# Performance work log

Measured on AMD Instinct MI355X. Metric: run time of the kernel, lower is better.

Reference implementation:

```python
"""Hybrid decoder layer with parallel head groups (Hymba-style integration).

One pre-RMSNorm, one combined input projection whose columns are partitioned between
an MLA head group (DeepSeek-V3 multi-head latent attention, low-rank q / kv, decoupled
rotary key, QK-norm, causal softmax swept over 128-query blocks) and a Gated DeltaNet
head group (short causal conv on q/k/v, L2-normalised q/k, per-head decay, chunked
delta rule). Each group output is multiplied by a SiLU gate path of its own width;
groups are concatenated and mapped back to D_MODEL by one output projection.

Inputs : x (BATCH, SEQ, D_MODEL) float32, positions (BATCH, SEQ) int32, per-layer weights.
Output : (BATCH, SEQ, D_MODEL).
"""
import math
import jax, jax.numpy as jnp
from jax import lax
import numpy as np


D_MODEL = 2048
BATCH = 4
SEQ = 8192
DEPTH = 1

MLA_HEADS = 8
MLA_NOPE_DIM = 128
MLA_ROPE_DIM = 64
MLA_QK_DIM = MLA_NOPE_DIM + MLA_ROPE_DIM
MLA_V_DIM = 128
MLA_Q_LORA = 512
MLA_KV_LORA = 256
MLA_WIDTH = MLA_HEADS * MLA_V_DIM
GDN_HEADS = 8
GDN_K_DIM = 128
GDN_V_DIM = 128
GDN_WIDTH = GDN_HEADS * GDN_V_DIM
GDN_QKV = 2 * GDN_HEADS * GDN_K_DIM + GDN_WIDTH
CONV_WIDTH = 4
CHUNK = 64
D_MIX = MLA_WIDTH + GDN_WIDTH
ROPE_THETA = 10000.0
NORM_EPS = 1e-6
Q_BLOCK = 128
SPLIT_SIZES = (MLA_Q_LORA, MLA_KV_LORA, MLA_ROPE_DIM, MLA_WIDTH,
               GDN_HEADS * GDN_K_DIM, GDN_HEADS * GDN_K_DIM, GDN_WIDTH,
               GDN_HEADS, GDN_HEADS, GDN_WIDTH)
IN_COLS = sum(SPLIT_SIZES)


def rms_norm(x, gain):
    xf = x.astype(jnp.float32)
    y = xf * lax.rsqrt(jnp.mean(xf * xf, axis=-1, keepdims=True) + NORM_EPS)
    return (y * gain.astype(jnp.float32)).astype(x.dtype)


def l2_norm(x):
    xf = x.astype(jnp.float32)
    return xf * lax.rsqrt(jnp.sum(xf * xf, axis=-1, keepdims=True) + NORM_EPS)


def rope(x, positions):
    half = x.shape[-1] // 2
    inv_freq = jnp.power(ROPE_THETA, -jnp.arange(half, dtype=jnp.float32) / half)
    ang = positions.astype(jnp.float32)[..., None] * inv_freq
    cos = jnp.cos(ang)[:, :, None, :]
    sin = jnp.sin(ang)[:, :, None, :]
    xf = x.astype(jnp.float32)
    x1, x2 = xf[..., :half], xf[..., half:]
    return jnp.concatenate([x1 * cos - x2 * sin, x2 * cos + x1 * sin], axis=-1).astype(x.dtype)


def mla_branch(cq, ckv, k_rope, positions, q_a_gain, kv_a_gain, w_uq, w_ukv, q_gain, k_gain):
    B, S, _ = cq.shape
    q = (rms_norm(cq, q_a_gain) @ w_uq).reshape(B, S, MLA_HEADS, MLA_QK_DIM)
    kv = (rms_norm(ckv, kv_a_gain) @ w_ukv).reshape(B, S, MLA_HEADS, MLA_NOPE_DIM + MLA_V_DIM)
    k_nope, v = kv[..., :MLA_NOPE_DIM], kv[..., MLA_NOPE_DIM:]
    k_shared = jnp.broadcast_to(k_rope[:, :, None, :], (B, S, MLA_HEADS, MLA_ROPE_DIM))
    k = jnp.concatenate([k_nope, k_shared], axis=-1)
    q = rms_norm(q, q_gain)
    k = rms_norm(k, k_gain)
    q = jnp.concatenate([q[..., :MLA_NOPE_DIM], rope(q[..., MLA_NOPE_DIM:], positions)], axis=-1)
    k = jnp.concatenate([k[..., :MLA_NOPE_DIM], rope(k[..., MLA_NOPE_DIM:], positions)], axis=-1)
    q = q.transpose(0, 2, 1, 3)
    k = k.transpose(0, 2, 1, 3)
    v = v.transpose(0, 2, 1, 3)
    scale = MLA_QK_DIM ** -0.5
    key_idx = jnp.arange(S)

    def block(i):
        start = i * Q_BLOCK
        qb = lax.dynamic_slice_in_dim(q, start, Q_BLOCK, axis=2)
        s = jnp.einsum('bhqd,bhkd->bhqk', qb, k, preferred_element_type=jnp.float32) * scale
        q_idx = start + jnp.arange(Q_BLOCK)
        s = jnp.where(key_idx[None, :] <= q_idx[:, None], s, -jnp.inf)
        p = jax.nn.softmax(s, axis=-1).astype(v.dtype)
        return jnp.einsum('bhqk,bhkd->bqhd', p, v)

    o = lax.map(block, jnp.arange(S // Q_BLOCK))
    return o.transpose(1, 0, 2, 3, 4).reshape(B, S, MLA_WIDTH)


def causal_conv_silu(x, w):
    S = x.shape[1]
    xp = jnp.pad(x, ((0, 0), (CONV_WIDTH - 1, 0), (0, 0)))
    y = xp[:, 0:S, :] * w[0]
    for j in range(1, CONV_WIDTH):
        y = y + xp[:, j:j + S, :] * w[j]
    return jax.nn.silu(y)


def chunked_gated_delta(q, k, v, g, beta):
    B, S, H, Dk = q.shape
    Dv = v.shape[-1]
    N = S // CHUNK

    def to_chunks(t):
        return t.reshape(B, N, CHUNK, H, t.shape[-1]).transpose(0, 3, 1, 2, 4)

    q, k, v = to_chunks(q), to_chunks(k), to_chunks(v)
    g = g.reshape(B, N, CHUNK, H).transpose(0, 3, 1, 2)
    beta = beta.reshape(B, N, CHUNK, H).transpose(0, 3, 1, 2)
    gc = jnp.cumsum(g, axis=-1)
    idx = jnp.arange(CHUNK)
    lower_incl = idx[:, None] >= idx[None, :]
    strict = idx[:, None] > idx[None, :]
    diff = gc[..., :, None] - gc[..., None, :]
    decay = jnp.where(lower_incl, jnp.exp(jnp.where(lower_incl, diff, 0.0)), 0.0)
    k_beta = k * beta[..., None]
    v_beta = v * beta[..., None]
    L = jnp.where(strict, jnp.einsum('bhncd,bhnjd->bhncj', k_beta, k) * decay, 0.0)
    eye = jnp.eye(CHUNK, dtype=jnp.float32)
    rhs = jnp.concatenate([v_beta, k_beta * jnp.exp(gc)[..., None]], axis=-1)
    sol = lax.linalg.triangular_solve(eye + L, rhs, left_side=True, lower=True, unit_diagonal=True)
    u, w = sol[..., :Dv], sol[..., Dv:]
    attn_intra = jnp.einsum('bhncd,bhnjd->bhncj', q, k) * decay
    q_dec = q * jnp.exp(gc)[..., None]
    k_dec = k * jnp.exp(gc[..., -1:] - gc)[..., None]
    g_last = jnp.exp(gc[..., -1])

    def mv(t):
        return jnp.moveaxis(t, 2, 0)

    xs = (mv(u), mv(w), mv(q_dec), mv(k_dec), mv(attn_intra), jnp.moveaxis(g_last, 2, 0))

    def step(state, inp):
        u_c, w_c, qd, kd, a_c, gl = inp
        v_new = u_c - jnp.einsum('bhck,bhkv->bhcv', w_c, state)
        o = jnp.einsum('bhck,bhkv->bhcv', qd, state) + jnp.einsum('bhcj,bhjv->bhcv', a_c, v_new)
        state = state * gl[..., None, None] + jnp.einsum('bhck,bhcv->bhkv', kd, v_new)
        return state, o

    state0 = jnp.zeros((B, H, Dk, Dv), jnp.float32)
    _, o = lax.scan(step, state0, xs)
    return o.transpose(1, 0, 3, 2, 4).reshape(B, S, H, Dv)


def gdn_branch(gq, gk, gv, ga, gb, conv_w, a_log, dt_bias, out_gain):
    B, S, _ = gq.shape
    qkv = causal_conv_silu(jnp.concatenate([gq, gk, gv], axis=-1), conv_w)
    hk = GDN_HEADS * GDN_K_DIM
    q = qkv[..., :hk].reshape(B, S, GDN_HEADS, GDN_K_DIM)
    k = qkv[..., hk:2 * hk].reshape(B, S, GDN_HEADS, GDN_K_DIM)
    v = qkv[..., 2 * hk:].reshape(B, S, GDN_HEADS, GDN_V_DIM).astype(jnp.float32)
    q = l2_norm(q) * (GDN_K_DIM ** -0.5)
    k = l2_norm(k)
    g = -jnp.exp(a_log.astype(jnp.float32)) * jax.nn.softplus(ga.astype(jnp.float32) + dt_bias.astype(jnp.float32))
    beta = jax.nn.sigmoid(gb.astype(jnp.float32))
    o = chunked_gated_delta(q, k, v, g, beta)
    o = rms_norm(o, out_gain).astype(gq.dtype)
    return o.reshape(B, S, GDN_WIDTH)


def setup_inputs(seed: int = 0) -> dict:
    key = jax.random.key(seed)
    ks = jax.random.split(key, 16)
    f32 = jnp.float32

    def dense(k, shape, fan_in):
        return jax.random.normal(k, shape, f32) * fan_in ** -0.5

    def gain(k, shape):
        return 1.0 + 0.02 * jax.random.normal(k, shape, f32)

    x = jax.random.normal(ks[0], (BATCH, SEQ, D_MODEL), f32)
    positions = (jax.random.randint(ks[1], (BATCH, 1), 0, 1024, jnp.int32)
                 + jnp.arange(SEQ, dtype=jnp.int32)[None, :])
    dt = jnp.exp(jax.random.uniform(ks[11], (DEPTH, GDN_HEADS), f32,
                                    minval=math.log(1e-3), maxval=math.log(1e-1)))
    dt_bias = dt + jnp.log(-jnp.expm1(-dt))
    a_log = jnp.log(jax.random.uniform(ks[12], (DEPTH, GDN_HEADS), f32, minval=1.0, maxval=16.0))
    return {
        'x': x,
        'positions': positions,
        'norm_gain': gain(ks[2], (DEPTH, D_MODEL)),
        'w_in': dense(ks[3], (DEPTH, D_MODEL, IN_COLS), D_MODEL),
        'mla_q_a_gain': gain(ks[4], (DEPTH, MLA_Q_LORA)),
        'mla_kv_a_gain': gain(ks[5], (DEPTH, MLA_KV_LORA)),
        'w_uq': dense(ks[6], (DEPTH, MLA_Q_LORA, MLA_HEADS * MLA_QK_DIM), MLA_Q_LORA),
        'w_ukv': dense(ks[7], (DEPTH, MLA_KV_LORA, MLA_HEADS * (MLA_NOPE_DIM + MLA_V_DIM)), MLA_KV_LORA),
        'mla_q_norm_gain': gain(ks[8], (DEPTH, MLA_QK_DIM)),
        'mla_k_norm_gain': gain(ks[9], (DEPTH, MLA_QK_DIM)),
        'gdn_conv_w': dense(ks[10], (DEPTH, CONV_WIDTH, GDN_QKV), CONV_WIDTH),
        'gdn_a_log': a_log,
        'gdn_dt_bias': dt_bias,
        'gdn_out_norm_gain': gain(ks[13], (DEPTH, GDN_V_DIM)),
        'w_out': dense(ks[14], (DEPTH, D_MIX, D_MODEL), D_MIX),
    }


def reference(x, positions, norm_gain, w_in, mla_q_a_gain, mla_kv_a_gain, w_uq, w_ukv,
              mla_q_norm_gain, mla_k_norm_gain, gdn_conv_w, gdn_a_log, gdn_dt_bias,
              gdn_out_norm_gain, w_out):
    B, S, _ = x.shape
    split_idx = np.cumsum(SPLIT_SIZES)[:-1].tolist()
    h = x
    for layer in range(DEPTH):
        xn = rms_norm(h, norm_gain[layer])
        proj = xn @ w_in[layer]
        cq, ckv, k_rope, mla_gate, gq, gk, gv, ga, gb, gdn_gate = jnp.split(proj, split_idx, axis=-1)
        o_mla = mla_branch(cq, ckv, k_rope, positions, mla_q_a_gain[layer], mla_kv_a_gain[layer],
                           w_uq[layer], w_ukv[layer], mla_q_norm_gain[layer], mla_k_norm_gain[layer])
        o_mla = o_mla * jax.nn.silu(mla_gate)
        o_gdn = gdn_branch(gq, gk, gv, ga, gb, gdn_conv_w[layer], gdn_a_log[layer],
                           gdn_dt_bias[layer], gdn_out_norm_gain[layer])
        o_gdn = o_gdn * jax.nn.silu(gdn_gate)
        mixed = jnp.concatenate([o_mla, o_gdn], axis=-1)
        h = h + mixed @ w_out[layer]
    return h
```

## Files before the change

### kernel.hip

```cpp
#include <hip/hip_runtime.h>
#include <hip/hip_cooperative_groups.h>
#include <cstdio>
#include <cstdint>
namespace cg = cooperative_groups;

#ifndef MULTI_LAUNCH
#define MULTI_LAUNCH 0
#endif

typedef unsigned short bf16_t;
typedef short bf16x8 __attribute__((ext_vector_type(8)));
typedef float f32x16 __attribute__((ext_vector_type(16)));
typedef float f32x4 __attribute__((ext_vector_type(4)));
typedef unsigned u32x4 __attribute__((ext_vector_type(4)));
typedef unsigned u32x2 __attribute__((ext_vector_type(2)));
typedef __bf16 bf2_t __attribute__((ext_vector_type(2)));
typedef float f2_t __attribute__((ext_vector_type(2)));

#define DI __device__ __forceinline__
#define MFMA(a, b, c) __builtin_amdgcn_mfma_f32_32x32x16_bf16((a), (b), (c), 0, 0, 0)

constexpr int T_ = 32768;
constexpr int SEQ_ = 8192;
constexpr int DM = 2048;
constexpr int LDK = 2112;
constexpr int NPAD = 6144;
constexpr int LDPA = 2944;
constexpr int LDPB = 3072;
constexpr int C_KR = 768, C_GAB = 832, C_MG = 896, C_GG = 1920;
constexpr float EPS = 1e-6f;
constexpr float QSCALE = 0.07216878364870323f * 1.4426950408889634f;

constexpr size_t WS_CTRL = 0;
constexpr size_t WS_SSQ = 4096;
constexpr size_t WS_GAB = WS_SSQ + 2 * 131072;
constexpr size_t WS_GLAST = WS_GAB + (size_t)T_ * 16 * 4;
constexpr size_t WS_WIN = WS_GLAST + 16384;
constexpr size_t WS_WUQ = WS_WIN + (size_t)NPAD * LDK * 2;
constexpr size_t WS_WUKV = WS_WUQ + (size_t)1536 * 512 * 2;
constexpr size_t WS_WOUT = WS_WUKV + (size_t)2048 * 256 * 2;
constexpr size_t WS_PA = WS_WOUT + (size_t)2048 * LDK * 2;
constexpr size_t WS_PB = WS_PA + (size_t)T_ * LDPA * 2;
constexpr size_t WS_XN = WS_PB + (size_t)T_ * LDPB * 2;
constexpr size_t WS_Q = WS_XN + (size_t)T_ * LDK * 2;
constexpr size_t WS_K = WS_Q + (size_t)T_ * 8 * 192 * 2;
constexpr size_t WS_VT = WS_K + (size_t)T_ * 8 * 192 * 2;
constexpr size_t WS_QD = WS_VT + (size_t)T_ * 1024 * 2;
constexpr size_t WS_KDT = WS_QD + (size_t)T_ * 1024 * 2;
constexpr size_t WS_A = WS_KDT + (size_t)T_ * 1024 * 2;
constexpr size_t WS_END = WS_A + (size_t)4096 * 4096 * 2;
constexpr size_t WS_MIXED = WS_PB;
constexpr size_t WS_UT = WS_XN;
constexpr size_t WS_W = WS_XN + (size_t)T_ * 1024 * 2;

constexpr int SMEM_MAIN = 73728;
constexpr int HALF_LDS = SMEM_MAIN + 128;
constexpr int SMEM_BYTES = 2 * HALF_LDS + 64;

struct Params {
    const float* x; const int* pos; const float* norm_gain; const float* w_in; const float* q_a_gain; const float* kv_a_gain;
    const float* w_uq; const float* w_ukv; const float* q_gain; const float* k_gain; const float* conv_w; const float* a_log;
    const float* dt_bias; const float* out_gain; const float* w_out; float* out; unsigned char* ws;
    int wave_u;
    int vb, vg;
    int wave8;
};

DI unsigned pk2(float a, float b) { f2_t v = {a, b}; bf2_t r = __builtin_convertvector(v, bf2_t); return __builtin_bit_cast(unsigned, r); }
DI bf16_t f2bf(float a) { return (bf16_t)(pk2(a, 0.f) & 0xffffu); }
DI float bflo(unsigned u) { return __uint_as_float(u << 16); }
DI float bfhi(unsigned u) { return __uint_as_float(u & 0xffff0000u); }
DI float bf2f(bf16_t v) { return __uint_as_float(((unsigned)v) << 16); }
DI int crow(int e, int h) { return (e & 3) + 8 * (e >> 2) + 4 * h; }
DI float wave_sum(float v) {
#pragma unroll
    for (int o = 1; o < 64; o <<= 1) v += __shfl_xor(v, o);
    return v;
}
template <int S> DI bf16x8 pack8(const f32x16& x) {
    u32x4 p;
    p.x = pk2(x[8 * S + 0], x[8 * S + 1]); p.y = pk2(x[8 * S + 2], x[8 * S + 3]);
    p.z = pk2(x[8 * S + 4], x[8 * S + 5]); p.w = pk2(x[8 * S + 6], x[8 * S + 7]);
    return __builtin_bit_cast(bf16x8, p);
}
DI bf16x8 ld_frag_perm(const bf16_t* p) {
    u32x2 lo = *(const u32x2*)p; u32x2 hi = *(const u32x2*)(p + 8);
    u32x4 v = {lo.x, lo.y, hi.x, hi.y};
    return __builtin_bit_cast(bf16x8, v);
}
DI int fresh_tid(const Params& p) { int t = p.wave_u * 64 + (int)__builtin_amdgcn_mbcnt_hi(~0u, __builtin_amdgcn_mbcnt_lo(~0u, 0u)); asm volatile("" : "+v"(t)); return t; }
DI unsigned gb_ld(unsigned* q) { return __hip_atomic_load(q, __ATOMIC_RELAXED, __HIP_MEMORY_SCOPE_AGENT); }
DI unsigned gb_add(unsigned* q, unsigned v) { return __hip_atomic_fetch_add(q, v, __ATOMIC_RELAXED, __HIP_MEMORY_SCOPE_AGENT); }
DI void grid_barrier(const Params& p, unsigned round  ) {
    asm volatile("s_waitcnt vmcnt(0)" ::: "memory");
    __syncthreads();
    if (p.wave8 == 0 && (fresh_tid(p) & 63) == 0) {
        unsigned* bar = (unsigned*)(p.ws + WS_CTRL);
        __builtin_amdgcn_fence(__ATOMIC_RELEASE, "agent");
        asm volatile("s_waitcnt vmcnt(0)" ::: "memory");
        const unsigned g = blockIdx.x & 7, nloc = gridDim.x >> 3;
        const unsigned old = gb_add(bar + 128 + g * 32, 1u);
        if (old + 1u == round * nloc) {
            const unsigned og = gb_add(bar + 512, 1u);
            if (og + 1u == round * 8u) gb_add(bar + 640, 1u);
        }
        while (gb_ld(bar + 640) < round) __builtin_amdgcn_s_sleep(1);
        __builtin_amdgcn_fence(__ATOMIC_ACQUIRE, "agent");
        asm volatile("s_waitcnt vmcnt(0)" ::: "memory");
    }
    __syncthreads();
}
DI float silu_f(float y) { return y / (1.f + __expf(-y)); }
DI void zero_acc(f32x16& a) {
#pragma unroll
    for (int e = 0; e < 16; ++e) a[e] = 0.f;
}

DI int win_src_col(int n) {
    if (n < 832) return n;
    if (n < 848) return 4928 + (n - 832);
    if (n < 896) return -1;
    if (n < 1920) return 832 + (n - 896);
    if (n < 2944) return 4944 + (n - 1920);
    if (n < 6016) return 1856 + (n - 2944);
    return -1;
}
template <int MODE>
DI void transpose_tile(const float* __restrict__ W, int K, int Nsrc, bf16_t* __restrict__ WT, int ldo, const float* __restrict__ gain, int k0, int n0,
                       unsigned char* smem, int tid) {
    bf16_t* t = (bf16_t*)smem;
#pragma unroll 4
    for (int i = 0; i < 16; ++i) {
        const int e = tid + 256 * i, kk = e >> 6, nn = e & 63;
        const int src = MODE == 0 ? win_src_col(n0 + nn) : (n0 + nn);
        float v = src >= 0 ? W[(size_t)(k0 + kk) * Nsrc + src] : 0.f;
        if (gain) v *= gain[k0 + kk];
        t[nn * 66 + kk] = f2bf(v);
    }
    __syncthreads();
#pragma unroll
    for (int i = 0; i < 2; ++i) {
        const int c = tid + 256 * i, nn = c >> 3, kc = c & 7;
        const unsigned* s = (const unsigned*)(t + nn * 66 + kc * 8);
        u32x4 o = {s[0], s[1], s[2], s[3]};
        *(u32x4*)(WT + (size_t)(n0 + nn) * ldo + k0 + kc * 8) = o;
    }
    __syncthreads();
}

DI void phase0(const Params& p, unsigned char* smem) {
    const int tid = fresh_tid(p), b = p.vb, G = p.vg;
    float* ssq = (float*)(p.ws + WS_SSQ);
    for (int i = b * 256 + tid; i < 65536; i += G * 256) ssq[i] = 0.f;
    if (b == 0) { for (int i = tid; i < 1024; i += 256) if (i < 64 || i >= 96) ((unsigned*)(p.ws + WS_CTRL))[i] = 0u; }
    if (b == 1 && tid < 32) ((float*)(p.ws + WS_CTRL + 256))[tid] = powf(10000.f, -(float)tid / 32.f);
    constexpr int T_IN = 32 * 96, T_UQ = 8 * 24, T_UKV = 4 * 32, T_OUT = 32 * 32;
    for (int it = b; it < T_IN + T_UQ + T_UKV + T_OUT; it += G) {
        int r = it; const int tid = fresh_tid(p);
        if (r < T_IN) { transpose_tile<0>(p.w_in, 2048, 5968, (bf16_t*)(p.ws + WS_WIN), LDK, nullptr, (r / 96) * 64, (r % 96) * 64, smem, tid); continue; }
        r -= T_IN;
        if (r < T_UQ) { transpose_tile<1>(p.w_uq, 512, 1536, (bf16_t*)(p.ws + WS_WUQ), 512, p.q_a_gain, (r / 24) * 64, (r % 24) * 64, smem, tid); continue; }
        r -= T_UQ;
        if (r < T_UKV) { transpose_tile<1>(p.w_ukv, 256, 2048, (bf16_t*)(p.ws + WS_WUKV), 256, p.kv_a_gain, (r / 32) * 64, (r % 32) * 64, smem, tid); continue; }
        r -= T_UKV;
        transpose_tile<1>(p.w_out, 2048, 2048, (bf16_t*)(p.ws + WS_WOUT), LDK, nullptr, (r / 32) * 64, (r % 32) * 64, smem, tid);
    }
    const int lane = tid & 63, wave = tid >> 6;
    bf16_t* xn = (bf16_t*)(p.ws + WS_XN);
    for (int row = b * 4 + wave; row < T_; row += G * 8) {
        const int row2 = row + G * 4;
        const f32x4* xr = (const f32x4*)(p.x + (size_t)row * DM);
        const f32x4* xr2 = (const f32x4*)(p.x + (size_t)row2 * DM);
        f32x4 v[8], w[8]; float ss = 0.f, ss2 = 0.f;
#pragma unroll
        for (int i = 0; i < 8; ++i) { v[i] = __builtin_nontemporal_load(xr + lane + 64 * i); w[i] = __builtin_nontemporal_load(xr2 + lane + 64 * i); }
#pragma unroll
        for (int i = 0; i < 8; ++i) {
            ss += v[i].x * v[i].x + v[i].y * v[i].y + v[i].z * v[i].z + v[i].w * v[i].w;
            ss2 += w[i].x * w[i].x + w[i].y * w[i].y + w[i].z * w[i].z + w[i].w * w[i].w;
        }
        ss = wave_sum(ss); ss2 = wave_sum(ss2);
        const float rs = rsqrtf(ss * (1.f / DM) + EPS), rs2 = rsqrtf(ss2 * (1.f / DM) + EPS);
#pragma unroll
        for (int i = 0; i < 8; ++i) {
            const f32x4 g = ((const f32x4*)p.norm_gain)[lane + 64 * i];
            u32x2 o; o.x = pk2(v[i].x * rs * g.x, v[i].y * rs * g.y); o.y = pk2(v[i].z * rs * g.z, v[i].w * rs * g.w);
            *(u32x2*)(xn + (size_t)row * LDK + (lane + 64 * i) * 4) = o;
            u32x2 o2; o2.x = pk2(w[i].x * rs2 * g.x, w[i].y * rs2 * g.y); o2.y = pk2(w[i].z * rs2 * g.z, w[i].w * rs2 * g.w);
            *(u32x2*)(xn + (size_t)row2 * LDK + (lane + 64 * i) * 4) = o2;
        }
    }
}

template <int BM, int BN, int BK, int WAVES_M, int WAVES_N, int UNSWAP_FROM>
DI void gemm_mainloop(const int tid, const bf16_t* __restrict__ A, int lda, const bf16_t* __restrict__ Bt, int ldb, int K, unsigned char* smem,
                      f32x16 (&acc)[BM / WAVES_M / 32][BN / WAVES_N / 32]) {
    constexpr int WM = BM / WAVES_M / 32, WN = BN / WAVES_N / 32;
    constexpr int LS = BK + 8;
    constexpr int A_ST = BM * LS * 2, B_ST = BN * LS * 2, STAGE = A_ST + B_ST;
    constexpr int CPR = BK / 8, NA = BM * CPR / 256, NB = BN * CPR / 256;
    static_assert(2 * STAGE <= SMEM_MAIN, "LDS");
    const int lane = tid & 63, wave = tid >> 6, r = lane & 31, h = lane >> 5;
    const int wm = wave / WAVES_N, wn = wave % WAVES_N;
    u32x4 ra[NA], rb[NB];
#pragma unroll
    for (int i = 0; i < WM; ++i)
#pragma unroll
        for (int j = 0; j < WN; ++j) zero_acc(acc[i][j]);
    const int nk = K / BK;
#define G_LOAD(kt)                                                                                              \
    {                                                                                                           \
        _Pragma("unroll") for (int i = 0; i < NA; ++i) { const int c = tid + 256 * i, row = c / CPR, kc = c % CPR; \
            ra[i] = *(const u32x4*)(A + (size_t)row * lda + (kt) * BK + kc * 8); }                              \
        _Pragma("unroll") for (int i = 0; i < NB; ++i) { const int c = tid + 256 * i, row = c / CPR, kc = c % CPR; \
            rb[i] = *(const u32x4*)(Bt + (size_t)row * ldb + (kt) * BK + kc * 8); }                             \
    }
#define G_STORE(buf)                                                                                            \
    {                                                                                                           \
        unsigned char* sa_ = smem + (buf) * STAGE; unsigned char* sb_ = sa_ + A_ST;                             \
        _Pragma("unroll") for (int i = 0; i < NA; ++i) { const int c = tid + 256 * i, row = c / CPR, kc = c % CPR; \
            *(u32x4*)(sa_ + (row * LS + kc * 8) * 2) = ra[i]; }                                                 \
        _Pragma("unroll") for (int i = 0; i < NB; ++i) { const int c = tid + 256 * i, row = c / CPR, kc = c % CPR; \
            *(u32x4*)(sb_ + (row * LS + kc * 8) * 2) = rb[i]; }                                                 \
    }
    G_LOAD(0); G_STORE(0); __syncthreads();
    for (int kt = 0; kt < nk; ++kt) {
        const int buf = kt & 1;
        if (kt + 1 < nk) G_LOAD(kt + 1);
        const unsigned char* sa_ = smem + buf * STAGE; const unsigned char* sb_ = sa_ + A_ST;
#pragma unroll
        for (int ks = 0; ks < BK / 16; ++ks) {
            bf16x8 af[WM], bfr[WN];
#pragma unroll
            for (int i = 0; i < WM; ++i) af[i] = *(const bf16x8*)(sa_ + (((wm * WM + i) * 32 + r) * LS + ks * 16 + h * 8) * 2);
#pragma unroll
            for (int j = 0; j < WN; ++j) bfr[j] = *(const bf16x8*)(sb_ + (((wn * WN + j) * 32 + r) * LS + ks * 16 + h * 8) * 2);
#pragma unroll
            for (int i = 0; i < WM; ++i)
#pragma unroll
                for (int j = 0; j < WN; ++j) {
                    if (j < UNSWAP_FROM) acc[i][j] = MFMA(bfr[j], af[i], acc[i][j]);
                    else acc[i][j] = MFMA(af[i], bfr[j], acc[i][j]);
                }
        }
        if (kt + 1 < nk) G_STORE(buf ^ 1);
        __syncthreads();
    }
#undef G_LOAD
#undef G_STORE
}

typedef __attribute__((address_space(3))) unsigned lds_u32;
#define MFMA16(a, b, c) __builtin_amdgcn_mfma_f32_16x16x32_bf16((a), (b), (c), 0, 0, 0)
DI void gemm3_mainloop(const int wave8, const int lane, const bf16_t* __restrict__ A, int lda, const bf16_t* __restrict__ Bt, int ldb, int K,
                       unsigned char* smem, f32x4 (&acc)[8][4]) {
    constexpr int STAGE = 512 * 128, B_OFF = 256 * 128;
    const int fr = lane & 15, fq = lane >> 4, wm = wave8 >> 2, wn = wave8 & 3;
    const int t512 = wave8 * 64 + lane;
#pragma unroll
    for (int i = 0; i < 8; ++i)
#pragma unroll
        for (int j = 0; j < 4; ++j) acc[i][j] = (f32x4){0.f, 0.f, 0.f, 0.f};
    const int nk = K / 64;
    const int srow = t512 >> 3, ssc = (t512 & 7) ^ ((srow >> 1) & 7);
    const bf16_t* ga = A + (size_t)srow * lda + ssc * 8;
    const bf16_t* gb = Bt + (size_t)srow * ldb + ssc * 8;
    unsigned char* sdst = smem + wave8 * 1024;
#define G3_LDA(buf, kt, i) __builtin_amdgcn_global_load_lds((const unsigned*)(ga + (size_t)((i) * 64) * lda + (kt) * 64), (lds_u32*)(sdst + (buf) * STAGE + (i) * 8192), 16, 0, 0)
#define G3_LDB(buf, kt, i) __builtin_amdgcn_global_load_lds((const unsigned*)(gb + (size_t)((i) * 64) * ldb + (kt) * 64), (lds_u32*)(sdst + (buf) * STAGE + B_OFF + (i) * 8192), 16, 0, 0)
    const int sw = (fr >> 1) & 7;
#define G3_HALF(buf, nbuf, kn, hf)                                                                               \
    {                                                                                                            \
        const unsigned char* sa_ = smem + (buf) * STAGE; const unsigned char* sb_ = sa_ + B_OFF;                 \
        const int co = (((hf) * 4 + fq) ^ sw) * 16;                                                              \
        bf16x8 af[8], bfr[4];                                                                                    \
        _Pragma("unroll") for (int j = 0; j < 4; ++j) bfr[j] = *(const bf16x8*)(sb_ + (wn * 64 + j * 16 + fr) * 128 + co); \
        _Pragma("unroll") for (int i = 0; i < 8; ++i) af[i] = *(const bf16x8*)(sa_ + (wm * 128 + i * 16 + fr) * 128 + co); \
        _Pragma("unroll") for (int i = 0; i < 8; ++i) {                                                            \
            _Pragma("unroll") for (int j = 0; j < 4; ++j) acc[i][j] = MFMA16(bfr[j], af[i], acc[i][j]);            \
            if (i < 4) { if ((hf) == 0) { G3_LDA(nbuf, kn, i); } else { G3_LDB(nbuf, kn, i); } }                  \
        }                                                                                                        \
        __builtin_amdgcn_sched_group_barrier(0x100, 12, 0);                                                      \
        _Pragma("unroll") for (int q = 0; q < 4; ++q) { __builtin_amdgcn_sched_group_barrier(0x008, 4, 0); __builtin_amdgcn_sched_group_barrier(0x020, 1, 0); } \
        __builtin_amdgcn_sched_group_barrier(0x008, 16, 0);                                                      \
    }
#define G3_STEP(buf, nbuf, kt)                                                                                   \
    {                                                                                                            \
        const int kn_ = ((kt) + 1 < nk) ? (kt) + 1 : (kt);         \
        G3_HALF(buf, nbuf, kn_, 0); G3_HALF(buf, nbuf, kn_, 1);                                                   \
        asm volatile("s_waitcnt vmcnt(0)" ::: "memory");                                                         \
        __builtin_amdgcn_s_barrier();                                                                            \
    }
    asm volatile("s_waitcnt vmcnt(0)" ::: "memory");
    G3_LDA(0, 0, 0); G3_LDA(0, 0, 1); G3_LDA(0, 0, 2); G3_LDA(0, 0, 3); G3_LDB(0, 0, 0); G3_LDB(0, 0, 1); G3_LDB(0, 0, 2); G3_LDB(0, 0, 3);
    asm volatile("s_waitcnt vmcnt(0)" ::: "memory");
    __builtin_amdgcn_s_barrier();
    for (int kt = 0; kt < nk; kt += 2) { G3_STEP(0, 1, kt); G3_STEP(1, 0, kt + 1); }
#undef G3_STEP
#undef G3_HALF
#undef G3_LDA
#undef G3_LDB
}

template <typename F> DI void for_tiles3(int MT, int NT, F f) {
    const int b = blockIdx.x, G = gridDim.x, xcd = b & 7, slot = b >> 3, slots = G >> 3;
    const int nsn = NT / 4, nsm = MT / 8;
    for (int sidx = xcd; sidx < nsn * nsm; sidx += 8) {
        const int sm = sidx / nsn, sn = sidx % nsn;
        for (int tl = slot; tl < 32; tl += slots) f(sm * 8 + (tl & 7), sn * 4 + (tl >> 3));
    }
}

DI void phase1(const Params& p, unsigned char* smem) {
    const bf16_t* xn = (const bf16_t*)(p.ws + WS_XN);
    const bf16_t* wt = (const bf16_t*)(p.ws + WS_WIN);
    bf16_t* pa = (bf16_t*)(p.ws + WS_PA); bf16_t* pb = (bf16_t*)(p.ws + WS_PB);
    float* ssq = (float*)(p.ws + WS_SSQ); float* gab = (float*)(p.ws + WS_GAB);
    for_tiles3(T_ / 256, NPAD / 256, [&](int mt, int nt) {
        const int lane = fresh_tid(p) & 63, fr = lane & 15, fq = lane >> 4, wm = p.wave8 >> 2, wn = p.wave8 & 3;
        f32x4 acc[8][4];
        gemm3_mainloop(p.wave8, lane, xn + (size_t)mt * 256 * LDK, LDK, wt + (size_t)nt * 256 * LDK, LDK, DM, smem, acc);
        const int c128 = nt * 2 + (wn >> 1);
        if (c128 >= 47) return;
        bf16_t* dst; int ld, c0;
        if (c128 < 23) { dst = pa; ld = LDPA; c0 = c128 * 128; } else { dst = pb; ld = LDPB; c0 = (c128 - 23) * 128; }
#pragma unroll
        for (int i = 0; i < 8; ++i) {
            const int m = mt * 256 + wm * 128 + i * 16 + fr;
// ... 275 lines not shown
        bf16_t* kdt = (bf16_t*)(p.ws + WS_KDT) + (size_t)item * 8192;
        const int d = tid & 127, ch = tid >> 7; const float gl = sgc[63];
#pragma unroll
        for (int c8 = 0; c8 < 4; ++c8) {
            float v[8];
#pragma unroll
            for (int e = 0; e < 8; ++e) { const int cc = ch * 32 + c8 * 8 + e; v[e] = bf2f(sk[cc * 136 + d]) * expf(gl - sgc[cc]); }
            u32x4 o; o.x = pk2(v[0], v[1]); o.y = pk2(v[2], v[3]); o.z = pk2(v[4], v[5]); o.w = pk2(v[6], v[7]);
            *(u32x4*)(kdt + d * 64 + ch * 32 + c8 * 8) = o;
        }
        if (tid == 0) ((float*)(p.ws + WS_GLAST))[item] = expf(gl);
    }
    __syncthreads();
}

DI void phase2(const Params& p, unsigned char* smem) {
    for (int it = p.vb; it < 8192; it += p.vg) {
        if (it < 4096) gdn_prep(p, it, smem);
        else if (it < 6144) { const int r = it - 4096; q_tile(p, r >> 3, r & 7, smem); }
        else { const int r = it - 6144; kv_tile(p, r >> 3, r & 7, smem); }
    }
}

DI void scan_item(const Params& p, int bh, unsigned char* smem) {
    const int tid = fresh_tid(p), lane = tid & 63, wave = tid >> 6, r = lane & 31, h = lane >> 5;
    const int hd = bh & 7, bb = bh >> 3;
    bf16_t* sw = (bf16_t*)smem; bf16_t* sqd = sw + 64 * 136; bf16_t* skdt = sqd + 64 * 136; bf16_t* sa = skdt + 128 * 72;
    const bf16_t* wg = (const bf16_t*)(p.ws + WS_W) + (size_t)bh * 128 * 8192;
    const bf16_t* qdg = (const bf16_t*)(p.ws + WS_QD) + (size_t)bh * 128 * 8192;
    const bf16_t* kdtg = (const bf16_t*)(p.ws + WS_KDT) + (size_t)bh * 128 * 8192;
    const bf16_t* ag = (const bf16_t*)(p.ws + WS_A) + (size_t)bh * 128 * 4096;
    const bf16_t* utg = (const bf16_t*)(p.ws + WS_UT) + (size_t)bh * 128 * 8192 + (wave * 32 + r) * 64 + 4 * h;
    const float* glg = (const float*)(p.ws + WS_GLAST) + bh * 128;
    bf16_t* og = (bf16_t*)(p.ws + WS_MIXED) + ((size_t)bb * SEQ_) * LDK + 1024 + hd * 128 + wave * 32 + r;
    __builtin_amdgcn_s_setprio(2);
    f32x16 S[4];
#pragma unroll
    for (int t = 0; t < 4; ++t) zero_acc(S[t]);
    u32x4 pw[4], pq[4], pk[4], pa2[2];
    u32x2 ur[2][4];
#define SC_LOAD(n)                                                                                                   \
    {                                                                                                                \
        _Pragma("unroll") for (int i = 0; i < 4; ++i) { const int c = tid + 256 * i;                                   \
            pw[i] = *(const u32x4*)(wg + (size_t)(n) * 8192 + c * 8); pq[i] = *(const u32x4*)(qdg + (size_t)(n) * 8192 + c * 8); \
            pk[i] = *(const u32x4*)(kdtg + (size_t)(n) * 8192 + c * 8); }                                            \
        _Pragma("unroll") for (int i = 0; i < 2; ++i) { const int c = tid + 256 * i; pa2[i] = *(const u32x4*)(ag + (size_t)(n) * 4096 + c * 8); } \
    }
#define UR_LOAD(n)                                                                                                   \
    {                                                                                                                \
        _Pragma("unroll") for (int ct = 0; ct < 2; ++ct) _Pragma("unroll") for (int g = 0; g < 4; ++g)                \
            ur[ct][g] = *(const u32x2*)(utg + (size_t)(n) * 8192 + ct * 32 + 8 * g);                                 \
    }
    SC_LOAD(0); UR_LOAD(0);
    float gl = glg[0];
    __syncthreads();
    for (int n = 0; n < 128; ++n) {
#pragma unroll
        for (int i = 0; i < 4; ++i) {
            const int c = tid + 256 * i;
            *(u32x4*)(sw + (c >> 4) * 136 + (c & 15) * 8) = pw[i];
            *(u32x4*)(sqd + (c >> 4) * 136 + (c & 15) * 8) = pq[i];
            *(u32x4*)(skdt + (c >> 3) * 72 + (c & 7) * 8) = pk[i];
        }
#pragma unroll
        for (int i = 0; i < 2; ++i) { const int c = tid + 256 * i; *(u32x4*)(sa + (c >> 3) * 72 + (c & 7) * 8) = pa2[i]; }
        __syncthreads();
        const int nn = n + 1 < 128 ? n + 1 : 127;
        SC_LOAD(nn);
        __builtin_amdgcn_sched_barrier(0);
        bf16x8 vf[2][2];
#pragma unroll
        for (int ct = 0; ct < 2; ++ct) {
            f32x16 ws; zero_acc(ws);
#pragma unroll
            for (int t = 0; t < 4; ++t) {
                bf16x8 sf[2]; sf[0] = pack8<0>(S[t]); sf[1] = pack8<1>(S[t]);
#pragma unroll
                for (int s = 0; s < 2; ++s) ws = MFMA(ld_frag_perm(sw + (ct * 32 + r) * 136 + 32 * t + 16 * s + 4 * h), sf[s], ws);
            }
#pragma unroll
            for (int g = 0; g < 4; ++g) {
                ws[4 * g] = bflo(ur[ct][g].x) - ws[4 * g]; ws[4 * g + 1] = bfhi(ur[ct][g].x) - ws[4 * g + 1];
                ws[4 * g + 2] = bflo(ur[ct][g].y) - ws[4 * g + 2]; ws[4 * g + 3] = bfhi(ur[ct][g].y) - ws[4 * g + 3];
            }
            vf[ct][0] = pack8<0>(ws); vf[ct][1] = pack8<1>(ws);
        }
        __builtin_amdgcn_sched_barrier(0);
        UR_LOAD(nn);
#pragma unroll
        for (int cr = 0; cr < 2; ++cr) {
            f32x16 o; zero_acc(o);
#pragma unroll
            for (int t = 0; t < 4; ++t) {
                bf16x8 sf[2]; sf[0] = pack8<0>(S[t]); sf[1] = pack8<1>(S[t]);
#pragma unroll
                for (int s = 0; s < 2; ++s) o = MFMA(ld_frag_perm(sqd + (cr * 32 + r) * 136 + 32 * t + 16 * s + 4 * h), sf[s], o);
            }
#pragma unroll
            for (int ct = 0; ct <= cr; ++ct)
#pragma unroll
                for (int s = 0; s < 2; ++s) o = MFMA(ld_frag_perm(sa + (cr * 32 + r) * 72 + ct * 32 + 16 * s + 4 * h), vf[ct][s], o);
#pragma unroll
            for (int e = 0; e < 16; ++e) og[(size_t)(n * 64 + cr * 32 + crow(e, h)) * LDK] = f2bf(o[e]);
        }
        __builtin_amdgcn_sched_barrier(0);
#pragma unroll
        for (int t = 0; t < 4; ++t) {
#pragma unroll
            for (int e = 0; e < 16; ++e) S[t][e] *= gl;
#pragma unroll
            for (int ct = 0; ct < 2; ++ct)
#pragma unroll
                for (int s = 0; s < 2; ++s) S[t] = MFMA(ld_frag_perm(skdt + (32 * t + r) * 72 + ct * 32 + 16 * s + 4 * h), vf[ct][s], S[t]);
        }
        gl = glg[nn];
        __syncthreads();
    }
#undef SC_LOAD
#undef UR_LOAD
    __builtin_amdgcn_s_setprio(0);
}

DI void phase_norm(const Params& p) {
    const int tid = fresh_tid(p), lane = tid & 63, wave = tid >> 6;
    const bf16_t* pa = (const bf16_t*)(p.ws + WS_PA); bf16_t* mixed = (bf16_t*)(p.ws + WS_MIXED);
    const int col = lane * 16;
    f32x4 gn[4];
#pragma unroll
    for (int i = 0; i < 4; ++i) gn[i] = *(const f32x4*)(p.out_gain + (col & 127) + 4 * i);
    for (int row = p.vb * 4 + wave; row < T_; row += p.vg * 4) {
        bf16_t* mp = mixed + (size_t)row * LDK + 1024 + col;
        const bf16_t* gp = pa + (size_t)row * LDPA + C_GG + col;
        const u32x4 a0 = *(const u32x4*)mp, a1 = *(const u32x4*)(mp + 8);
        const u32x4 g0 = *(const u32x4*)gp, g1 = *(const u32x4*)(gp + 8);
        float v[16] = {bflo(a0.x), bfhi(a0.x), bflo(a0.y), bfhi(a0.y), bflo(a0.z), bfhi(a0.z), bflo(a0.w), bfhi(a0.w),
                       bflo(a1.x), bfhi(a1.x), bflo(a1.y), bfhi(a1.y), bflo(a1.z), bfhi(a1.z), bflo(a1.w), bfhi(a1.w)};
        const float gt[16] = {bflo(g0.x), bfhi(g0.x), bflo(g0.y), bfhi(g0.y), bflo(g0.z), bfhi(g0.z), bflo(g0.w), bfhi(g0.w),
                              bflo(g1.x), bfhi(g1.x), bflo(g1.y), bfhi(g1.y), bflo(g1.z), bfhi(g1.z), bflo(g1.w), bfhi(g1.w)};
        float ss = 0.f;
#pragma unroll
        for (int i = 0; i < 16; ++i) ss += v[i] * v[i];
        ss += __shfl_xor(ss, 1); ss += __shfl_xor(ss, 2); ss += __shfl_xor(ss, 4);
        const float rs = rsqrtf(ss * (1.f / 128.f) + EPS);
#pragma unroll
        for (int i = 0; i < 16; ++i) v[i] = v[i] * rs * gn[i >> 2][i & 3] * silu_f(gt[i]);
        u32x4 o0, o1;
        o0.x = pk2(v[0], v[1]); o0.y = pk2(v[2], v[3]); o0.z = pk2(v[4], v[5]); o0.w = pk2(v[6], v[7]);
        o1.x = pk2(v[8], v[9]); o1.y = pk2(v[10], v[11]); o1.z = pk2(v[12], v[13]); o1.w = pk2(v[14], v[15]);
        *(u32x4*)mp = o0; *(u32x4*)(mp + 8) = o1;
    }
}

DI void attn_item(const Params& p, int bh, int qb, unsigned char* smem) {
    const int tid = fresh_tid(p), lane = tid & 63, wave = tid >> 6, r = lane & 31, h = lane >> 5;
    const int hd = bh & 7, bb = bh >> 3;
    constexpr int KST = 32 * 200, VST = 128 * 40, STG = KST + VST;
    bf16_t* sbase = (bf16_t*)smem;
    const int qrow = qb * 128 + wave * 32 + r;
    const bf16_t* Qg = (const bf16_t*)(p.ws + WS_Q) + ((size_t)bh * SEQ_ + qrow) * 192;
    const bf16_t* Kg = (const bf16_t*)(p.ws + WS_K) + (size_t)bh * SEQ_ * 192;
    const bf16_t* Vg = (const bf16_t*)(p.ws + WS_VT) + (size_t)bh * 128 * SEQ_;
    bf16x8 qf[12];
#pragma unroll
    for (int ks = 0; ks < 12; ++ks) qf[ks] = *(const bf16x8*)(Qg + ks * 16 + h * 8);
    f32x16 O[4];
#pragma unroll
    for (int t = 0; t < 4; ++t) zero_acc(O[t]);
    float m_run = -INFINITY, l_run = 0.f;
    const int ntiles = 4 * qb + 4;
    const int wrow0 = qb * 128 + wave * 32;
    u32x4 rk[3], rv[2];
#define KV_LOAD(jt)                                                                                                    \
    {                                                                                                                  \
        _Pragma("unroll") for (int i = 0; i < 3; ++i) { const int c = tid + 256 * i, row = c / 24, kc = c % 24;          \
            rk[i] = *(const u32x4*)(Kg + (size_t)((jt) * 32 + row) * 192 + kc * 8); }                                  \
        _Pragma("unroll") for (int i = 0; i < 2; ++i) { const int c = tid + 256 * i, row = c >> 2, kc = c & 3;           \
            rv[i] = *(const u32x4*)(Vg + (size_t)row * SEQ_ + (jt) * 32 + kc * 8); }                                   \
    }
#define KV_STORE(buf)                                                                                                  \
    {                                                                                                                  \
        bf16_t* sk_ = sbase + (buf) * STG; bf16_t* sv_ = sk_ + KST;                                                    \
        _Pragma("unroll") for (int i = 0; i < 3; ++i) { const int c = tid + 256 * i, row = c / 24, kc = c % 24;          \
            *(u32x4*)(sk_ + row * 200 + kc * 8) = rk[i]; }                                                             \
        _Pragma("unroll") for (int i = 0; i < 2; ++i) { const int c = tid + 256 * i, row = c >> 2, kc = c & 3;           \
            *(u32x4*)(sv_ + row * 40 + kc * 8) = rv[i]; }                                                              \
    }
    KV_LOAD(0);
    __syncthreads();
    KV_STORE(0);
    if (ntiles > 1) KV_LOAD(1);
    __syncthreads();
    for (int jt = 0; jt < ntiles; ++jt) {
        if (jt + 1 < ntiles) KV_STORE((jt + 1) & 1);
        if (jt + 2 < ntiles) KV_LOAD(jt + 2);
        const int key0 = jt * 32;
        if (key0 <= wrow0) {
            const bf16_t* sK = sbase + (jt & 1) * STG; const bf16_t* sV = sK + KST;
            f32x16 sc; zero_acc(sc);
            {
                bf16x8 kf[12];
#pragma unroll
                for (int ks = 0; ks < 12; ++ks) kf[ks] = *(const bf16x8*)(sK + r * 200 + ks * 16 + h * 8);
#pragma unroll
                for (int ks = 0; ks < 12; ++ks) sc = MFMA(kf[ks], qf[ks], sc);
                __builtin_amdgcn_sched_group_barrier(0x100, 6, 0);
#pragma unroll
                for (int q = 0; q < 6; ++q) { __builtin_amdgcn_sched_group_barrier(0x008, 1, 0); __builtin_amdgcn_sched_group_barrier(0x100, 1, 0); }
                __builtin_amdgcn_sched_group_barrier(0x008, 6, 0);
            }
            if (key0 == wrow0) {
#pragma unroll
                for (int e = 0; e < 16; ++e) if (key0 + crow(e, h) > qrow) sc[e] = -INFINITY;
            }
            if (jt == 0) {
                float mx = sc[0];
#pragma unroll
                for (int e = 1; e < 16; ++e) mx = fmaxf(mx, sc[e]);
                m_run = fmaxf(mx, __shfl_xor(mx, 32));
            }
            float ls = 0.f;
#pragma unroll
            for (int e = 0; e < 16; ++e) { const float pv = __builtin_amdgcn_exp2f(sc[e] - m_run); sc[e] = pv; ls += pv; }
            l_run += ls;
            bf16x8 pf[2]; pf[0] = pack8<0>(sc); pf[1] = pack8<1>(sc);
            {
                bf16x8 vfr[2][4];
#pragma unroll
                for (int s = 0; s < 2; ++s)
#pragma unroll
                    for (int t = 0; t < 4; ++t) vfr[s][t] = ld_frag_perm(sV + (t * 32 + r) * 40 + 16 * s + 4 * h);
#pragma unroll
                for (int s = 0; s < 2; ++s)
#pragma unroll
                    for (int t = 0; t < 4; ++t) O[t] = MFMA(vfr[s][t], pf[s], O[t]);
                __builtin_amdgcn_sched_group_barrier(0x100, 8, 0);
#pragma unroll
                for (int q = 0; q < 4; ++q) { __builtin_amdgcn_sched_group_barrier(0x008, 1, 0); __builtin_amdgcn_sched_group_barrier(0x100, 2, 0); }
                __builtin_amdgcn_sched_group_barrier(0x008, 4, 0);
            }
        }
        __syncthreads();
    }
#undef KV_LOAD
#undef KV_STORE
    l_run += __shfl_xor(l_run, 32);
    const float inv = 1.f / l_run;
    const size_t tok = (size_t)bb * SEQ_ + qrow;
    const bf16_t* gp = (const bf16_t*)(p.ws + WS_PA) + tok * LDPA + C_MG + hd * 128;
    bf16_t* mp = (bf16_t*)(p.ws + WS_MIXED) + tok * LDK + hd * 128;
#pragma unroll
    for (int t = 0; t < 4; ++t)
#pragma unroll
        for (int g = 0; g < 4; ++g) {
            const int dv = t * 32 + 8 * g + 4 * h;
            const u32x2 gt = *(const u32x2*)(gp + dv);
            u32x2 ov;
            ov.x = pk2(O[t][4 * g] * inv * silu_f(bflo(gt.x)), O[t][4 * g + 1] * inv * silu_f(bfhi(gt.x)));
            ov.y = pk2(O[t][4 * g + 2] * inv * silu_f(bflo(gt.y)), O[t][4 * g + 3] * inv * silu_f(bfhi(gt.y)));
            *(u32x2*)(mp + dv) = ov;
        }
}

DI void phase3(const Params& p, unsigned char* smem, int* s_item) {
    unsigned* ctr = (unsigned*)(p.ws + WS_CTRL);
    if (p.vb < 64) {
        if ((p.vb & 1) == 0) scan_item(p, p.vb >> 1, smem);
        else { __syncthreads(); for (int n = 0; n < 128; ++n) { __syncthreads(); __syncthreads(); } }
    }
    for (;;) {
        if ((p.vb & 1) == 0 && fresh_tid(p) == 0) *s_item = (int)atomicAdd(ctr, 1u);
        __syncthreads();
        const int pair = *s_item;
        __syncthreads();
        if (pair >= 1024) break;
        const int item = pair * 2 + (p.vb & 1);
        attn_item(p, item & 31, 63 - (item >> 5), smem);
    }
}

DI void phase4(const Params& p, unsigned char* smem) {
    const bf16_t* mixed = (const bf16_t*)(p.ws + WS_MIXED);
    const bf16_t* wt = (const bf16_t*)(p.ws + WS_WOUT);
    for_tiles3(T_ / 256, 2048 / 256, [&](int mt, int nt) {
        const int lane = fresh_tid(p) & 63, fr = lane & 15, fq = lane >> 4, wm = p.wave8 >> 2, wn = p.wave8 & 3;
        f32x4 acc[8][4];
        gemm3_mainloop(p.wave8, lane, mixed + (size_t)mt * 256 * LDK, LDK, wt + (size_t)nt * 256 * LDK, LDK, 2048, smem, acc);
#pragma unroll
        for (int i = 0; i < 8; ++i) {
            const size_t m = (size_t)mt * 256 + wm * 128 + i * 16 + fr;
#pragma unroll
            for (int j = 0; j < 4; ++j) {
                const int c = nt * 256 + wn * 64 + j * 16 + fq * 4;
                const f32x4 xv = __builtin_nontemporal_load((const f32x4*)(p.x + m * DM + c));
                *(f32x4*)(p.out + m * DM + c) = xv + acc[i][j];
            }
        }
    });
}

__global__ void __launch_bounds__(512, 2) hymba_fwd(Params pin) {
    extern __shared__ __attribute__((aligned(16))) unsigned char smem[];
    Params p = pin;
    p.wave8 = __builtin_amdgcn_readfirstlane((int)(threadIdx.x >> 6));
    p.wave_u = p.wave8 & 3;
    const int half = p.wave8 >> 2;
    p.vb = blockIdx.x * 2 + half; p.vg = gridDim.x * 2;
    unsigned char* smem_h = smem + half * HALF_LDS;
    int* s_item = (int*)(smem + 2 * HALF_LDS);
    phase0(p, smem_h);
    cg::this_grid().sync();
    phase1(p, smem);
    grid_barrier(p, 1);
    phase2(p, smem_h);
    grid_barrier(p, 2);
    phase3(p, smem_h, s_item);
    grid_barrier(p, 3);
    phase_norm(p);
    grid_barrier(p, 4);
    phase4(p, smem);
}

extern "C" void kernel_launch(void* const* d_in, const int* in_sizes, int n_in, void* d_out, int out_size, void* d_ws, size_t ws_size,
                              hipStream_t stream) {
    static int grid_blocks = 0;
    if (grid_blocks == 0) {
        if (n_in != 15 || ws_size < WS_END) { fprintf(stderr, "kernel_launch: unexpected n_in %d or ws_size %zu (< %zu)\n", n_in, ws_size, (size_t)WS_END); grid_blocks = -1; return; }
        int dev = 0, cus = 0, per_cu = 0;
        (void)hipGetDevice(&dev);
        (void)hipDeviceGetAttribute(&cus, hipDeviceAttributeMultiprocessorCount, dev);
        (void)hipFuncSetAttribute((const void*)hymba_fwd, hipFuncAttributeMaxDynamicSharedMemorySize, SMEM_BYTES);
        (void)hipOccupancyMaxActiveBlocksPerMultiprocessor(&per_cu, (const void*)hymba_fwd, 512, SMEM_BYTES);
        grid_blocks = cus;
        grid_blocks -= grid_blocks % 8;
    }
    if (grid_blocks < 0) return;
    Params p{};
    p.x = (const float*)d_in[0]; p.pos = (const int*)d_in[1]; p.norm_gain = (const float*)d_in[2]; p.w_in = (const float*)d_in[3];
    p.q_a_gain = (const float*)d_in[4]; p.kv_a_gain = (const float*)d_in[5]; p.w_uq = (const float*)d_in[6]; p.w_ukv = (const float*)d_in[7];
    p.q_gain = (const float*)d_in[8]; p.k_gain = (const float*)d_in[9]; p.conv_w = (const float*)d_in[10]; p.a_log = (const float*)d_in[11];
    p.dt_bias = (const float*)d_in[12]; p.out_gain = (const float*)d_in[13]; p.w_out = (const float*)d_in[14];
    p.out = (float*)d_out; p.ws = (unsigned char*)d_ws;
    void* args[] = {&p};
    hipError_t e = hipLaunchCooperativeKernel((const void*)hymba_fwd, dim3(grid_blocks), dim3(512), args, SMEM_BYTES, stream);
    if (e != hipSuccess) fprintf(stderr, "cooperative launch failed: %s (grid %d)\n", hipGetErrorString(e), grid_blocks);
}
```

Measured before the change: 2.912 ms.

## Widen attention work items to 256-query blocks across the full workgroup

The attention phase now hands each full 512-thread workgroup a 256-query block, with eight waves sharing one K/V tile stream. Before, each half-workgroup took its own 128-query block. Each staged K/V tile is now reused by twice as many query rows, so fewer loads are needed per query and each item costs less scheduling overhead. The trade-off is coarser load balancing, and the scan step still runs on half-workgroups ahead of the attention loop. Separately, the nontemporal loads of x in the norm and output-residual phases become plain loads, which may let x stay cached between phases.

```diff
diff --git a/kernel.hip b/kernel.hip
--- a/kernel.hip
+++ b/kernel.hip
@@ -173,7 +173,7 @@
         const f32x4* xr2 = (const f32x4*)(p.x + (size_t)row2 * DM);
         f32x4 v[8], w[8]; float ss = 0.f, ss2 = 0.f;
 #pragma unroll
-        for (int i = 0; i < 8; ++i) { v[i] = __builtin_nontemporal_load(xr + lane + 64 * i); w[i] = __builtin_nontemporal_load(xr2 + lane + 64 * i); }
+        for (int i = 0; i < 8; ++i) { v[i] = xr[lane + 64 * i]; w[i] = xr2[lane + 64 * i]; }
 #pragma unroll
         for (int i = 0; i < 8; ++i) {
             ss += v[i].x * v[i].x + v[i].y * v[i].y + v[i].z * v[i].z + v[i].w * v[i].w;
@@ -755,11 +755,11 @@
 }
 
 DI void attn_item(const Params& p, int bh, int qb, unsigned char* smem) {
-    const int tid = fresh_tid(p), lane = tid & 63, wave = tid >> 6, r = lane & 31, h = lane >> 5;
+    const int lane = fresh_tid(p) & 63, wave = p.wave8, tid = wave * 64 + lane, r = lane & 31, h = lane >> 5;
     const int hd = bh & 7, bb = bh >> 3;
     constexpr int KST = 32 * 200, VST = 128 * 40, STG = KST + VST;
     bf16_t* sbase = (bf16_t*)smem;
-    const int qrow = qb * 128 + wave * 32 + r;
+    const int qrow = qb * 256 + wave * 32 + r;
     const bf16_t* Qg = (const bf16_t*)(p.ws + WS_Q) + ((size_t)bh * SEQ_ + qrow) * 192;
     const bf16_t* Kg = (const bf16_t*)(p.ws + WS_K) + (size_t)bh * SEQ_ * 192;
     const bf16_t* Vg = (const bf16_t*)(p.ws + WS_VT) + (size_t)bh * 128 * SEQ_;
@@ -770,23 +770,22 @@
 #pragma unroll
     for (int t = 0; t < 4; ++t) zero_acc(O[t]);
     float m_run = -INFINITY, l_run = 0.f;
-    const int ntiles = 4 * qb + 4;
-    const int wrow0 = qb * 128 + wave * 32;
-    u32x4 rk[3], rv[2];
+    const int ntiles = 8 * qb + 8;
+    const int wrow0 = qb * 256 + wave * 32;
+    const bool lo = wave < 4;
+    u32x4 rk[2], rv[1];
 #define KV_LOAD(jt)                                                                                                    \
     {                                                                                                                  \
-        _Pragma("unroll") for (int i = 0; i < 3; ++i) { const int c = tid + 256 * i, row = c / 24, kc = c % 24;          \
-            rk[i] = *(const u32x4*)(Kg + (size_t)((jt) * 32 + row) * 192 + kc * 8); }                                  \
-        _Pragma("unroll") for (int i = 0; i < 2; ++i) { const int c = tid + 256 * i, row = c >> 2, kc = c & 3;           \
-            rv[i] = *(const u32x4*)(Vg + (size_t)row * SEQ_ + (jt) * 32 + kc * 8); }                                   \
+        { const int c = tid, row = c / 24, kc = c % 24; rk[0] = *(const u32x4*)(Kg + (size_t)((jt) * 32 + row) * 192 + kc * 8); } \
+        if (lo) { const int c = tid + 512, row = c / 24, kc = c % 24; rk[1] = *(const u32x4*)(Kg + (size_t)((jt) * 32 + row) * 192 + kc * 8); } \
+        { const int row = tid >> 2, kc = tid & 3; rv[0] = *(const u32x4*)(Vg + (size_t)row * SEQ_ + (jt) * 32 + kc * 8); } \
     }
 #define KV_STORE(buf)                                                                                                  \
     {                                                                                                                  \
         bf16_t* sk_ = sbase + (buf) * STG; bf16_t* sv_ = sk_ + KST;                                                    \
-        _Pragma("unroll") for (int i = 0; i < 3; ++i) { const int c = tid + 256 * i, row = c / 24, kc = c % 24;          \
-            *(u32x4*)(sk_ + row * 200 + kc * 8) = rk[i]; }                                                             \
-        _Pragma("unroll") for (int i = 0; i < 2; ++i) { const int c = tid + 256 * i, row = c >> 2, kc = c & 3;           \
-            *(u32x4*)(sv_ + row * 40 + kc * 8) = rv[i]; }                                                              \
+        { const int c = tid, row = c / 24, kc = c % 24; *(u32x4*)(sk_ + row * 200 + kc * 8) = rk[0]; }                 \
+        if (lo) { const int c = tid + 512, row = c / 24, kc = c % 24; *(u32x4*)(sk_ + row * 200 + kc * 8) = rk[1]; }   \
+        { const int row = tid >> 2, kc = tid & 3; *(u32x4*)(sv_ + row * 40 + kc * 8) = rv[0]; }                        \
     }
     KV_LOAD(0);
     __syncthreads();
@@ -864,7 +863,7 @@
         }
 }
 
-DI void phase3(const Params& p, unsigned char* smem, int* s_item) {
+DI void phase3(const Params& p, unsigned char* smem, unsigned char* smem_wg, int* s_item) {
     unsigned* ctr = (unsigned*)(p.ws + WS_CTRL);
     if (p.vb < 64) {
         if ((p.vb & 1) == 0) scan_item(p, p.vb >> 1, smem);
@@ -873,11 +872,10 @@
     for (;;) {
         if ((p.vb & 1) == 0 && fresh_tid(p) == 0) *s_item = (int)atomicAdd(ctr, 1u);
         __syncthreads();
-        const int pair = *s_item;
+        const int item = *s_item;
         __syncthreads();
-        if (pair >= 1024) break;
-        const int item = pair * 2 + (p.vb & 1);
-        attn_item(p, item & 31, 63 - (item >> 5), smem);
+        if (item >= 1024) break;
+        attn_item(p, item & 31, 31 - (item >> 5), smem_wg);
     }
 }
 
@@ -894,7 +892,7 @@
 #pragma unroll
             for (int j = 0; j < 4; ++j) {
                 const int c = nt * 256 + wn * 64 + j * 16 + fq * 4;
-                const f32x4 xv = __builtin_nontemporal_load((const f32x4*)(p.x + m * DM + c));
+                const f32x4 xv = *(const f32x4*)(p.x + m * DM + c);
                 *(f32x4*)(p.out + m * DM + c) = xv + acc[i][j];
             }
         }
@@ -916,7 +914,7 @@
     grid_barrier(p, 1);
     phase2(p, smem_h);
     grid_barrier(p, 2);
-    phase3(p, smem_h, s_item);
+    phase3(p, smem_h, smem, s_item);
     grid_barrier(p, 3);
     phase_norm(p);
     grid_barrier(p, 4);
```

Measured after the change: 2.795 ms. 1.04x faster.
